# Optimization experiments

Hardware: AMD Instinct MI355X
Metric: run time of the kernel (lower is better)

Reference implementation:

```python
import math
import jax, jax.numpy as jnp
from jax import lax

D_MODEL = 1024
BATCH = 8
SEQ = 8192
DEPTH = 1
DEC_BATCH = 8
DEC_SEQ = 2048

D_SSM = D_MODEL // 2
SSM_GROUP = 16
N_SSM_GROUPS = D_SSM // SSM_GROUP
SSM_STATE = 64
D_HYENA = D_MODEL - D_SSM
HYENA_ORDER = 2
HYENA_SHORT = 3
HYENA_BANDS = 8
HYENA_POS_DIM = 1 + 2 * HYENA_BANDS
HYENA_FILTER_HIDDEN = 64
HYENA_TIME_SCALE = 4096.0
HYENA_MAX_PERIOD = 10000.0
N_FILTERS = HYENA_ORDER * 2 * D_HYENA
D_IN = D_SSM + (HYENA_ORDER + 1) * D_HYENA
D_FF = 128 * math.ceil(8 * D_MODEL / 3 / 128)
LN_EPS = 1e-5
RMS_EPS = 1e-6
FILTER_EPS = 1e-6
DEEPNORM_ALPHA = (2.0 * DEPTH) ** 0.25
DEEPNORM_BETA = (8.0 * DEPTH) ** -0.25


F32 = jnp.float32


def _layer_norm(x, g, b):
    xf = x.astype(F32)
    mu = jnp.mean(xf, axis=-1, keepdims=True)
    xc = xf - mu
    var = jnp.mean(xc * xc, axis=-1, keepdims=True)
    return (xc * lax.rsqrt(var + LN_EPS) * g.astype(F32) + b.astype(F32)).astype(x.dtype)


def _rms_norm(x, g, dtype):
    xf = x.astype(F32)
    ms = jnp.mean(xf * xf, axis=-1, keepdims=True)
    return (xf * lax.rsqrt(ms + RMS_EPS) * g.astype(F32)).astype(dtype)


def _swiglu(x, w_gate, w_up, w_down):
    return (jax.nn.silu(x @ w_gate) * (x @ w_up)) @ w_down


def _ffn_sublayer(x, w_gate, w_up, w_down, ln_g, ln_b):
    return _layer_norm(DEEPNORM_ALPHA * x + 0.5 * _swiglu(x, w_gate, w_up, w_down), ln_g, ln_b)


def _short_conv(x, w, b):
    L = x.shape[1]
    pad = HYENA_SHORT // 2
    xp = jnp.pad(x, ((0, 0), (pad, pad), (0, 0)))
    y = b
    for j in range(HYENA_SHORT):
        y = y + xp[:, j:j + L] * w[j]
    return y


def _complex_linear_combine(e1, e2):
    a1r, a1i, b1r, b1i = e1
    a2r, a2i, b2r, b2i = e2
    ar = a2r * a1r - a2i * a1i
    ai = a2r * a1i + a2i * a1r
    br = a2r * b1r - a2i * b1i + b2r
    bi = a2r * b1i + a2i * b1r + b2i
    return ar, ai, br, bi


def _s5_discretize(lam_re, lam_im, log_step, b_re, b_im):
    step = jnp.exp(log_step)[:, None]
    mag = jnp.exp(lam_re * step)
    ar = mag * jnp.cos(lam_im * step)
    ai = mag * jnp.sin(lam_im * step)
    nr = ar - 1.0
    ni = ai
    den = lam_re * lam_re + lam_im * lam_im
    qr = (nr * lam_re + ni * lam_im) / den
    qi = (ni * lam_re - nr * lam_im) / den
    bbr = qr[..., None] * b_re - qi[..., None] * b_im
    bbi = qr[..., None] * b_im + qi[..., None] * b_re
    return ar, ai, bbr, bbi


def _s5_scan(u, ar, ai, bbr, bbi, c_re, c_im, reverse):
    L = u.shape[0]
    bur = jnp.einsum('lgh,gph->lgp', u, bbr)
    bui = jnp.einsum('lgh,gph->lgp', u, bbi)
    a_r = jnp.broadcast_to(ar, (L,) + ar.shape)
    a_i = jnp.broadcast_to(ai, (L,) + ai.shape)
    _, _, hr, hi = lax.associative_scan(_complex_linear_combine, (a_r, a_i, bur, bui),
                                        reverse=reverse, axis=0)
    return jnp.einsum('lgp,ghp->lgh', hr, c_re) - jnp.einsum('lgp,ghp->lgh', hi, c_im)


def _s5_mixer(u, lam_re, lam_im, log_step, b_re, b_im, c_re, c_im, d):
    nb, L, _ = u.shape
    ug = u.astype(F32).reshape(nb, L, N_SSM_GROUPS, SSM_GROUP)
    lam_re, lam_im, log_step = lam_re.astype(F32), lam_im.astype(F32), log_step.astype(F32)
    b_re, b_im, c_re, c_im = b_re.astype(F32), b_im.astype(F32), c_re.astype(F32), c_im.astype(F32)
    d = d.astype(F32)
    fwd = _s5_discretize(lam_re[0], lam_im[0], log_step[0], b_re[0], b_im[0])
    bwd = _s5_discretize(lam_re[1], lam_im[1], log_step[1], b_re[1], b_im[1])

    def one_sequence(us):
        yf = _s5_scan(us, *fwd, c_re[0], c_im[0], False)
        yb = _s5_scan(us, *bwd, c_re[1], c_im[1], True)
        return yf + yb + d * us

    y = lax.map(one_sequence, ug)
    return y.reshape(nb, L, D_SSM)


def _hyena_filter_spectrum(L, w1, b1, w2, b2, w3, sin_freq, log_decay):
    w1, b1, w2, b2, w3 = (a.astype(F32) for a in (w1, b1, w2, b2, w3))
    sin_freq, log_decay = sin_freq.astype(F32), log_decay.astype(F32)
    t = jnp.arange(L, dtype=F32)
    t_lin = t / HYENA_TIME_SCALE
    omega = jnp.exp(-math.log(HYENA_MAX_PERIOD) * jnp.arange(HYENA_BANDS, dtype=F32) / HYENA_BANDS)
    ang = t[:, None] * omega[None, :]
    feats = jnp.concatenate([t_lin[:, None], jnp.sin(ang), jnp.cos(ang)], axis=-1)
    hdn = jnp.sin(sin_freq[0] * (feats @ w1 + b1))
    hdn = jnp.sin(sin_freq[1] * (hdn @ w2 + b2))
    filt = (hdn @ w3) * jnp.exp(-t_lin[:, None] * jnp.exp(log_decay)[None, :])
    filt = filt.reshape(L, HYENA_ORDER, 2, D_HYENA)
    fwd = filt[:, :, 0]
    bwd = filt[:, :, 1]
    k = jnp.concatenate([fwd, jnp.zeros((1, HYENA_ORDER, D_HYENA), F32), bwd[:0:-1]], axis=0)
    k = k / (jnp.sum(jnp.abs(k), axis=0, keepdims=True) + FILTER_EPS)
    return jnp.fft.rfft(k, axis=0)


def _hyena_mixer(v, gates, k_f, bias):
    L = v.shape[1]
    n = 2 * L
    z = v
    for o in range(HYENA_ORDER):
        zf = jnp.fft.rfft(z, n=n, axis=1)
        y = jnp.fft.irfft(zf * k_f[None, :, o], n=n, axis=1)[:, :L]
        z = gates[o] * (y + bias[o] * z)
    return z


def _mixing_sublayer(h, w_in,
                     ssm_lam_re, ssm_lam_im, ssm_log_step, ssm_b_re, ssm_b_im, ssm_c_re, ssm_c_im,
                     ssm_d, ssm_glu_w, ssm_glu_b, ssm_norm_g,
                     hy_short_w, hy_short_b, hy_filt_w1, hy_filt_b1, hy_filt_w2, hy_filt_b2,
                     hy_filt_w3, hy_sin_freq, hy_log_decay, hy_bias, hy_norm_g, w_out):
    proj = h @ w_in
    u = proj[..., :D_SSM]
    hy = _short_conv(proj[..., D_SSM:], hy_short_w, hy_short_b).astype(F32)
    v = hy[..., :D_HYENA]
    gates = [hy[..., D_HYENA * (o + 1):D_HYENA * (o + 2)] for o in range(HYENA_ORDER)]

    y_ssm = _s5_mixer(u, ssm_lam_re, ssm_lam_im, ssm_log_step, ssm_b_re, ssm_b_im,
                      ssm_c_re, ssm_c_im, ssm_d)
    g = jax.nn.gelu(y_ssm)
    y_ssm = g * jax.nn.sigmoid(g @ ssm_glu_w.astype(F32) + ssm_glu_b.astype(F32))

    k_f = _hyena_filter_spectrum(h.shape[1], hy_filt_w1, hy_filt_b1, hy_filt_w2, hy_filt_b2,
                                 hy_filt_w3, hy_sin_freq, hy_log_decay)
    y_hy = _hyena_mixer(v, gates, k_f, hy_bias.astype(F32))

    mixed = jnp.concatenate([_rms_norm(y_ssm, ssm_norm_g, h.dtype),
                             _rms_norm(y_hy, hy_norm_g, h.dtype)], axis=-1)
    return mixed @ w_out


def _run_trunk(x, ffn1_w_gate, ffn1_w_up, ffn1_w_down, ln1_g, ln1_b, w_in,
               ssm_lam_re, ssm_lam_im, ssm_log_step, ssm_b_re, ssm_b_im, ssm_c_re, ssm_c_im,
               ssm_d, ssm_glu_w, ssm_glu_b, ssm_norm_g,
               hy_short_w, hy_short_b, hy_filt_w1, hy_filt_b1, hy_filt_w2, hy_filt_b2, hy_filt_w3,
               hy_sin_freq, hy_log_decay, hy_bias, hy_norm_g, w_out, ln2_g, ln2_b,
               ffn2_w_gate, ffn2_w_up, ffn2_w_down, ln3_g, ln3_b):
    for l in range(DEPTH):
        x = _ffn_sublayer(x, ffn1_w_gate[l], ffn1_w_up[l], ffn1_w_down[l], ln1_g[l], ln1_b[l])
        mix = _mixing_sublayer(x, w_in[l],
                               ssm_lam_re[l], ssm_lam_im[l], ssm_log_step[l], ssm_b_re[l], ssm_b_im[l],
                               ssm_c_re[l], ssm_c_im[l], ssm_d[l], ssm_glu_w[l], ssm_glu_b[l], ssm_norm_g[l],
                               hy_short_w[l], hy_short_b[l], hy_filt_w1[l], hy_filt_b1[l], hy_filt_w2[l],
                               hy_filt_b2[l], hy_filt_w3[l], hy_sin_freq[l], hy_log_decay[l], hy_bias[l],
                               hy_norm_g[l], w_out[l])
        x = _layer_norm(DEEPNORM_ALPHA * x + mix, ln2_g[l], ln2_b[l])
        x = _ffn_sublayer(x, ffn2_w_gate[l], ffn2_w_up[l], ffn2_w_down[l], ln3_g[l], ln3_b[l])
    return x


def setup_inputs(seed: int = 0) -> dict:
    key = jax.random.key(seed)
    ks = iter(jax.random.split(key, 48))
    nrm = lambda shape, scale: scale * jax.random.normal(next(ks), shape, F32)
    G, H, P = N_SSM_GROUPS, SSM_GROUP, SSM_STATE
    Dp = DEPTH

    x_prompt = jax.random.normal(next(ks), (BATCH, SEQ, D_MODEL), F32)
    x_sample = jax.random.normal(next(ks), (DEC_BATCH, DEC_SEQ, D_MODEL), F32)

    ffn1_w_gate = nrm((Dp, D_MODEL, D_FF), D_MODEL ** -0.5)
    ffn1_w_up = nrm((Dp, D_MODEL, D_FF), D_MODEL ** -0.5)
    ffn1_w_down = nrm((Dp, D_FF, D_MODEL), DEEPNORM_BETA * D_FF ** -0.5)
    ln1_g = 1.0 + nrm((Dp, D_MODEL), 0.02)
    ln1_b = nrm((Dp, D_MODEL), 0.02)

    w_in = nrm((Dp, D_MODEL, D_IN), D_MODEL ** -0.5)

    ssm_lam_re = -0.5 + nrm((Dp, 2, G, P), 0.01)
    ssm_lam_im = jnp.pi * jnp.arange(P, dtype=F32) + nrm((Dp, 2, G, P), 0.01)
    ssm_log_step = jax.random.uniform(next(ks), (Dp, 2, G), F32, math.log(1e-3), math.log(1e-1))
    ssm_b_re = nrm((Dp, 2, G, P, H), (2.0 * H) ** -0.5)
    ssm_b_im = nrm((Dp, 2, G, P, H), (2.0 * H) ** -0.5)
    ssm_c_re = nrm((Dp, 2, G, H, P), (2.0 * P) ** -0.5)
    ssm_c_im = nrm((Dp, 2, G, H, P), (2.0 * P) ** -0.5)
    ssm_d = nrm((Dp, G, H), 1.0)
    ssm_glu_w = nrm((Dp, D_SSM, D_SSM), D_SSM ** -0.5)
    ssm_glu_b = nrm((Dp, D_SSM), 0.02)
    ssm_norm_g = 1.0 + nrm((Dp, D_SSM), 0.02)

    hy_short_w = nrm((Dp, HYENA_SHORT, (HYENA_ORDER + 1) * D_HYENA), HYENA_SHORT ** -0.5)
    hy_short_b = nrm((Dp, (HYENA_ORDER + 1) * D_HYENA), 0.02)
# ... rest of the reference not shown
```

## Files before the change

kernel.hip:

```cpp
#include <hip/hip_runtime.h>
#include <hip/hip_cooperative_groups.h>
#include <cstdio>
#include <cstdint>
namespace cg = cooperative_groups;

#define LAS __attribute__((address_space(3)))
typedef unsigned short bf16_t;
typedef short bf16x8 __attribute__((ext_vector_type(8)));
typedef float f32x4 __attribute__((ext_vector_type(4)));
typedef float f32x2 __attribute__((ext_vector_type(2)));
typedef float f32x16 __attribute__((ext_vector_type(16)));
typedef unsigned u32x4 __attribute__((ext_vector_type(4)));
typedef unsigned u32x2 __attribute__((ext_vector_type(2)));
struct __attribute__((packed, aligned(4))) U4A4 { unsigned x, y, z, w; };

constexpr int MP = 65536, MS = 16384, MT = 81920, DM = 1024, FF = 2816, DIN = 2048;
constexpr int LP = 8192, LS = 2048;
constexpr int NCHUNK = MT / 16;
constexpr float ALPHA = 1.189207115002721f;
constexpr float LN_EPS = 1e-5f, RMS_EPS = 1e-6f, FILTER_EPS = 1e-6f;
constexpr int NTHREADS = 512, NWAVES = 8;
constexpr int LDS_BYTES = 147456;

constexpr size_t MiB = 1u << 20;
constexpr size_t WS_WGU1 = 0 * MiB, WS_WD1 = 12 * MiB, WS_WIN = 18 * MiB, WS_WGLU = 22 * MiB, WS_WOUT = 23 * MiB, WS_WGU2 = 25 * MiB, WS_WD2 = 36 * MiB;
constexpr size_t WS_WEND = 42 * MiB, WS_WMAT = 46 * MiB, WS_SCAN = 54 * MiB, WS_PART = 55 * MiB  ;
constexpr size_t WS_XB = 58 * MiB;
constexpr size_t WS_H = 218 * MiB;
constexpr size_t WS_YHY = 658 * MiB;
constexpr size_t WS_FRAW = 738 * MiB;
constexpr size_t WS_FP = 802 * MiB;
constexpr size_t WS_FS = 868 * MiB;
constexpr size_t WS_END = 886 * MiB;

__device__ __forceinline__ unsigned f2bf(float f) { unsigned u = __builtin_bit_cast(unsigned, f); return (u + 0x7fffu + ((u >> 16) & 1u)) >> 16; }
__device__ __forceinline__ unsigned pk2(float lo, float hi) { unsigned r; asm("v_cvt_pk_bf16_f32 %0, %1, %2" : "=v"(r) : "v"(lo), "v"(hi)); return r; }
__device__ __forceinline__ float bf_lo(unsigned u) { return __builtin_bit_cast(float, u << 16); }
__device__ __forceinline__ float bf_hi(unsigned u) { return __builtin_bit_cast(float, u & 0xffff0000u); }
__device__ __forceinline__ float bf2f(bf16_t h) { return __builtin_bit_cast(float, (unsigned)h << 16); }
__device__ __forceinline__ float wave_sum(float v) {
#pragma unroll
    for (int o = 1; o < 64; o <<= 1) v += __shfl_xor(v, o);
    return v;
}
#define LDS_WAIT() asm volatile("s_waitcnt lgkmcnt(0)" ::: "memory")

namespace pg8 {
constexpr int BM = 256, BK = 64, HALF = 128, HTB = HALF * BK * 2, NXCD = 8, WGM = 8;
__device__ __forceinline__ int lds_byte(int r, int c) { const int st = (r >> 4) * 2 + (c >> 5), rr = r & 15, cc = c & 31, ob = rr * 64 + cc * 2; return st * 1024 + (ob ^ (((ob >> 9) & 1) << 5)); }
__device__ __forceinline__ void stage_rc(int b, int& R, int& C) { const int st = b / 1024, sb = b % 1024, swz = sb ^ (((sb >> 9) & 1) << 5); R = (st >> 1) * 16 + swz / 64; C = (st & 1) * 32 + (swz % 64) / 2; }
__device__ __forceinline__ int perm32(int rho) { const int n = rho >> 4, i = rho & 15; return 8 * (i >> 2) + 4 * n + (i & 3); }
struct Unit { int pm, pn; };
struct Gemm { const bf16_t* A; const bf16_t* Bt; int K, lda, ldb; };
struct StaticOrder {
    int nM, nN, nwg, G, c;
    __device__ void init(int M, int N, int G_, int c_) { nM = M / BM; nN = N / BM; nwg = nM * nN; G = G_; c = c_; }
// ... 120 lines not shown
#pragma unroll
                    for (int j = 0; j < 4; ++j) { const float gt = acc[ai][0][m][n][j], up = acc[ai][1][m][n][j]; o[n][j] = gt * sigmoidf(gt) * up; }
                *gp<u32x4>(H, off0 + (unsigned)((ai * HALF + m * 16) * FF) * 2u) = pack8(o[0], o[1]);
            }
    }
};
struct EpiResid {
    const float* x0; const float* x1; float* out; float s;
    __device__ __forceinline__ void operator()(const Acc& acc, const Unit& u, int wr, int wc, int fr, int fq) const {
        const int row0 = u.pm * BM + wr * 64 + fr, col0 = u.pn * BM + wc * 32 + 8 * fq;
        const bool lo = u.pm * BM < MP;
        const float* xb = lo ? x0 : x1;
        const unsigned xoff0 = (unsigned)((lo ? row0 : row0 - MP) * DM + col0) * 4u, ooff0 = (unsigned)(row0 * DM + col0) * 4u;
#pragma unroll
        for (int ai = 0; ai < 2; ++ai)
#pragma unroll
            for (int m = 0; m < 4; ++m) {
                const unsigned d = (unsigned)((ai * HALF + m * 16) * DM) * 4u;
#pragma unroll
                for (int bj = 0; bj < 2; ++bj) {
                    const f32x4 a = *gp<const f32x4>(xb, xoff0 + d + bj * HALF * 4), b = *gp<const f32x4>(xb, xoff0 + d + bj * HALF * 4 + 16);
                    *gp<f32x4>(out, ooff0 + d + bj * HALF * 4) = a * ALPHA + acc[ai][bj][m][0] * s;
                    *gp<f32x4>(out, ooff0 + d + bj * HALF * 4 + 16) = b * ALPHA + acc[ai][bj][m][1] * s;
                }
            }
    }
};
struct EpiWin {
    bf16_t* UEXT; bf16_t* PHY;
    __device__ __forceinline__ void operator()(const Acc& acc, const Unit& u, int wr, int wc, int fr, int fq) const {
        const int row0 = u.pm * BM + wr * 64 + fr, col0 = u.pn * BM + wc * 32 + 8 * fq;
        if (u.pn < 2) {
#pragma unroll
            for (int ai = 0; ai < 2; ++ai)
#pragma unroll
                for (int m = 0; m < 4; ++m) {
                    const int row = row0 + ai * HALF + m * 16, chunk = row >> 4, tl = row & 15;
#pragma unroll
                    for (int bj = 0; bj < 2; ++bj) { const int c0 = col0 + bj * HALF, g = c0 >> 4, h0 = c0 & 15;
                        *gp<u32x4>(UEXT, (unsigned)((g * NCHUNK + chunk) * 512 + tl * 16 + h0) * 2u) = pack8(acc[ai][bj][m][0], acc[ai][bj][m][1]); }
                }
        } else {
            const unsigned off0 = (unsigned)((col0 - 512) * MT + row0) * 2u;
#pragma unroll
            for (int bj = 0; bj < 2; ++bj)
#pragma unroll
// ... 210 lines not shown
    int ty, r = it;
    if (r < 1024) ty = 0; else { ty = 1; r -= 1024; }
    const int ntc = ty ? 4 : 16;
    const int tch = r % ntc; r /= ntc; const int ctile = r & 15; r >>= 4; const int dir = r & 1, o = r >> 1;
    const int L = ty ? LS : LP, RLEN = 2 * L + 64, C0 = L + 32, np = ty ? 64 : 256;
    const int cc = lane & 31, half = lane >> 5, c = ctile * 32 + cc, n = o * 1024 + dir * 512 + c;
    const float* PART = (const float*)(P.ws + WS_PART); const float* FRAW = (const float*)(P.ws + WS_FRAW);
    float s = 0.f;
    for (int i = 0; i < np; ++i) s += PART[(size_t)i * 2048 + o * 1024 + c] + PART[(size_t)i * 2048 + o * 1024 + 512 + c];
    const float inv = 1.0f / (s + FILTER_EPS);
    bf16_t* F = (bf16_t*)(P.ws + (ty ? WS_FS : WS_FP));
    for (int tt0 = tch * 512; tt0 < tch * 512 + 512; tt0 += 64) {
#pragma unroll 8
        for (int i = 0; i < 32; ++i) { const int tl = 2 * i + half; scr[tl * 33 + cc] = FRAW[(size_t)(tt0 + tl) * 2048 + n] * inv; }
        LDS_WAIT();
        const int t = tt0 + lane; const int idx = dir ? C0 + t : C0 - t; const bool wr = !(dir && t == 0);
        for (int c2 = 0; c2 < 32; ++c2) { const bf16_t v = (bf16_t)f2bf(scr[lane * 33 + c2]); bf16_t* dst = F + (size_t)(o * 512 + ctile * 32 + c2) * (2 * RLEN);
            if (wr) { dst[idx] = v; dst[RLEN + idx - 1] = v; } }
        LDS_WAIT();
    }
}
constexpr int N_FNORM_ITEMS = 1024 + 256;

__device__ __forceinline__ void ln_rows(float* X, bf16_t* XB, const float* gam, const float* bet, int gw, int ngw, int lane, bool wb) {
    f32x4 gv[4], bv[4];
#pragma unroll
    for (int j = 0; j < 4; ++j) { gv[j] = *(const f32x4*)(gam + 4 * lane + 256 * j); bv[j] = *(const f32x4*)(bet + 4 * lane + 256 * j); }
    for (int m = gw; m < MT; m += ngw) {
        float* xr = X + (size_t)m * DM + 4 * lane; f32x4 v[4]; float s = 0.f;
#pragma unroll
        for (int j = 0; j < 4; ++j) { v[j] = *(const f32x4*)(xr + 256 * j); s += (v[j][0] + v[j][1]) + (v[j][2] + v[j][3]); }
        const float mean = wave_sum(s) * (1.f / DM); float s2 = 0.f;
#pragma unroll
        for (int j = 0; j < 4; ++j) { v[j] = v[j] - mean; s2 += (v[j][0] * v[j][0] + v[j][1] * v[j][1]) + (v[j][2] * v[j][2] + v[j][3] * v[j][3]); }
        const float rstd = 1.f / sqrtf(wave_sum(s2) * (1.f / DM) + LN_EPS);
#pragma unroll
        for (int j = 0; j < 4; ++j) { const f32x4 o = v[j] * rstd * gv[j] + bv[j]; *(f32x4*)(xr + 256 * j) = o;
            if (wb) { u32x2 w; w.x = pk2(o[0], o[1]); w.y = pk2(o[2], o[3]); *(u32x2*)(XB + (size_t)m * DM + 4 * lane + 256 * j) = w; } }
    }
}

constexpr int ZERO_OFF = 131072;
#ifndef RING
#define RING 4
#endif
__device__ __forceinline__ u32x4 ld_filt(const bf16_t* p) { const U4A4 v = *(const U4A4*)p; u32x4 w; w.x = v.x; w.y = v.y; w.z = v.z; w.w = v.w; return w; }

constexpr int ZB = 4096;
template <int NB>
__device__ __forceinline__ void hyena_unit(LAS unsigned char* lds, const Params& P, int c, int ty) {
    constexpr int L = NB * 32, NT = NB / 32, RLEN = 2 * L + 64, C0 = L + 32, BPW = NB / 8, ZBYTES = NB * 8 * 64;
    constexpr int HB = 2;
    int tid_ = threadIdx.x; asm volatile("" : "+v"(tid_));
    const int tid = tid_, wave = __builtin_amdgcn_readfirstlane(tid >> 6), lane = tid & 63, n = lane & 31, hh = lane >> 5;
    const int tb = ty ? MP : 0;
    const bf16_t* PHY = (const bf16_t*)(P.ws + WS_H + 160 * MiB);
    bf16_t* YHY = (bf16_t*)(P.ws + WS_YHY);
    const bf16_t* FILT = (const bf16_t*)(P.ws + (ty ? WS_FS : WS_FP));
    const float* sw = P.in[I_HSW]; const float* sb = P.in[I_HSB];
    LAS unsigned char* Z = lds + ZB;
    {
        const bf16_t* pv = PHY + (size_t)c * MT + tb;
        const float w0 = sw[c], w1 = sw[1536 + c], w2 = sw[3072 + c], bb = sb[c];
        if (tid < 224) *(LAS u32x4*)(lds + ZB - 3584 + tid * 16) = (u32x4){0u, 0u, 0u, 0u};
        else if (tid < 448) *(LAS u32x4*)(lds + ZB + ZBYTES + (tid - 224) * 16) = (u32x4){0u, 0u, 0u, 0u};
#pragma unroll 4
        for (int ci = tid; ci < L; ci += NTHREADS) {
            const int b = ci / (L / 8), t0 = (ci % (L / 8)) * 8;
            const bf16_t* p = pv + (size_t)b * L + t0;
            const u32x4 raw = *(const u32x4*)p;
            float x[10];
            x[0] = t0 > 0 ? bf2f(p[-1]) : 0.f; x[9] = (t0 + 8 < L) ? bf2f(p[8]) : 0.f;
            x[1] = bf_lo(raw.x); x[2] = bf_hi(raw.x); x[3] = bf_lo(raw.y); x[4] = bf_hi(raw.y); x[5] = bf_lo(raw.z); x[6] = bf_hi(raw.z); x[7] = bf_lo(raw.w); x[8] = bf_hi(raw.w);
            float v[8];
#pragma unroll
            for (int e = 0; e < 8; ++e) v[e] = bb + w0 * x[e] + w1 * x[e + 1] + w2 * x[e + 2];
            u32x4 o; o.x = pk2(v[0], v[1]); o.y = pk2(v[2], v[3]); o.z = pk2(v[4], v[5]); o.w = pk2(v[6], v[7]);
            const int row = (t0 >> 5) * 8 + b, chunk = (t0 & 31) >> 3;
            *(LAS u32x4*)(Z + row * 64 + ((chunk ^ ((row >> 2) & 3)) << 4)) = o;
        }
    }
    __syncthreads();
    const int i_lo = wave * BPW;
    const int swE = (n >> 2) & 3, swO = ((n >> 2) + 2) & 3;
    const int offE0 = n * 64 + ((hh ^ swE) << 4), offE1 = n * 64 + (((2 + hh) ^ swE) << 4);
    const int offO0 = n * 64 + ((hh ^ swO) << 4), offO1 = n * 64 + (((2 + hh) ^ swO) << 4);
#pragma unroll 1
    for (int o = 0; o < 2; ++o) {
        const bf16_t* R0 = FILT + (size_t)(o * 512 + c) * (2 * RLEN);
        const int rl = ((n & 1) * (RLEN - 1) + (C0 - n + 8 * hh)) * 2;
        f32x16 acc[NT];
#pragma unroll
        for (int T = 0; T < NT; ++T)
#pragma unroll
            for (int e = 0; e < 16; ++e) acc[T][e] = 0.f;
        const int d0 = i_lo - (NB - 1); constexpr int nd = NB + BPW - 1;
        u32x4 ring[RING][2];
#pragma unroll
        for (int u = 0; u < RING; ++u) { ring[u][0] = ld_filt(gp<const bf16_t>(R0, (unsigned)(rl - 64 * (d0 + u)))); ring[u][1] = ld_filt(gp<const bf16_t>(R0, (unsigned)(rl - 64 * (d0 + u) + 32))); }
#define HY_ROTATE(dd) const bf16x8 A0 = __builtin_bit_cast(bf16x8, ring[0][0]), A1 = __builtin_bit_cast(bf16x8, ring[0][1]); _Pragma("unroll") for (int u = 0; u + 1 < RING; ++u) { ring[u][0] = ring[u + 1][0]; ring[u][1] = ring[u + 1][1]; } \
        if ((dd) + RING < nd) { ring[RING - 1][0] = ld_filt(gp<const bf16_t>(R0, (unsigned)(rl - 64 * (d0 + (dd) + RING)))); ring[RING - 1][1] = ld_filt(gp<const bf16_t>(R0, (unsigned)(rl - 64 * (d0 + (dd) + RING) + 32))); }
#define HY_EDGE(dd) { HY_ROTATE(dd) const int jb = i_lo - (d0 + (dd)); const int base0 = jb * 512 + ((jb & 1) ? offO0 : offE0), base1 = jb * 512 + ((jb & 1) ? offO1 : offE1); \
        _Pragma("unroll") for (int bi = 0; bi < NT / HB; ++bi) { const int j0 = jb + 4 * HB * bi; if (j0 > -4 * HB && j0 < NB) { bf16x8 be[2 * HB]; \
            _Pragma("unroll") for (int q = 0; q < HB; ++q) { be[2 * q] = *(const LAS bf16x8*)(Z + base0 + (bi * HB + q) * 2048); be[2 * q + 1] = *(const LAS bf16x8*)(Z + base1 + (bi * HB + q) * 2048); } \
            _Pragma("unroll") for (int q = 0; q < HB; ++q) acc[bi * HB + q] = __builtin_amdgcn_mfma_f32_32x32x16_bf16(A0, be[2 * q], acc[bi * HB + q], 0, 0, 0); \
            _Pragma("unroll") for (int q = 0; q < HB; ++q) acc[bi * HB + q] = __builtin_amdgcn_mfma_f32_32x32x16_bf16(A1, be[2 * q + 1], acc[bi * HB + q], 0, 0, 0); } } }
#pragma unroll 1
        for (int dd = 0; dd < BPW - 1; ++dd) HY_EDGE(dd)
        {
            constexpr int NBATCH = NT / HB;
            bf16x8 Bq[2][2 * HB];
#define HY_BASES(jb_) const int base0 = (jb_) * 512 + (((jb_) & 1) ? offO0 : offE0), base1 = (jb_) * 512 + (((jb_) & 1) ? offO1 : offE1)
#define HY_READ(buf, bi) _Pragma("unroll") for (int q = 0; q < HB; ++q) { Bq[buf][2 * q] = *(const LAS bf16x8*)(Z + base0 + ((bi) * HB + q) * 2048); Bq[buf][2 * q + 1] = *(const LAS bf16x8*)(Z + base1 + ((bi) * HB + q) * 2048); }
            { HY_BASES(i_lo - (d0 + BPW - 1)); HY_READ(0, 0) }
#pragma unroll 1
            for (int dd = BPW - 1; dd < NB; ++dd) {
                HY_ROTATE(dd)
                const int jb = i_lo - (d0 + dd);
#pragma unroll
                for (int bi = 0; bi < NBATCH; ++bi) {
                    if (bi + 1 < NBATCH) { HY_BASES(jb); HY_READ((bi + 1) & 1, bi + 1) }
                    else if (dd + 1 < NB) { HY_BASES(jb - 1); HY_READ((bi + 1) & 1, 0) }
#pragma unroll
                    for (int q = 0; q < HB; ++q) acc[bi * HB + q] = __builtin_amdgcn_mfma_f32_32x32x16_bf16(A0, Bq[bi & 1][2 * q], acc[bi * HB + q], 0, 0, 0);
#pragma unroll
                    for (int q = 0; q < HB; ++q) acc[bi * HB + q] = __builtin_amdgcn_mfma_f32_32x32x16_bf16(A1, Bq[bi & 1][2 * q + 1], acc[bi * HB + q], 0, 0, 0);
                }
                if constexpr (NBATCH & 1) {
#pragma unroll
                    for (int q = 0; q < 2 * HB; ++q) Bq[0][q] = Bq[1][q];
                }
            }
#undef HY_READ
#undef HY_BASES
        }
#pragma unroll 1
        for (int dd = NB; dd < nd; ++dd) HY_EDGE(dd)
#undef HY_EDGE
#undef HY_ROTATE
        __syncthreads();
        {
            int l3 = threadIdx.x; asm volatile("" : "+v"(l3));
            const int n3 = l3 & 31, h3 = (l3 >> 5) & 1;
            const int gch = 512 * (o + 1) + c;
            const bf16_t* pg = PHY + (size_t)gch * MT + tb;
            bf16_t* py = YHY + (size_t)c * MT + tb;
            const float w0 = sw[gch], w1 = sw[1536 + gch], w2 = sw[3072 + gch], bb = sb[gch];
            const float hb = P.in[I_HBIAS][o * 512 + c];
            const int b = n3 & 7;
            u32x2 graw[2][4]; float gxm[2][4], gxp[2][4];
#define HY_GLOAD(buf, T_) { const int ib_ = i_lo + 4 * (T_) + (n3 >> 3); _Pragma("unroll") for (int rg = 0; rg < 4; ++rg) { const int t = 32 * ib_ + 8 * rg + 4 * h3; const unsigned go = (unsigned)(b * L + t) * 2u; \
                graw[buf][rg] = *gp<const u32x2>(pg, go); gxm[buf][rg] = t > 0 ? bf2f(*gp<const bf16_t>(pg, go - 2u)) : 0.f; gxp[buf][rg] = (t + 4 < L) ? bf2f(*gp<const bf16_t>(pg, go + 8u)) : 0.f; } }
            HY_GLOAD(0, 0)
#pragma unroll
            for (int T = 0; T < NT; ++T) {
                const int ib = i_lo + 4 * T + (n3 >> 3), row = ib * 8 + b;
                if (T + 1 < NT) HY_GLOAD((T + 1) & 1, T + 1)
#pragma unroll
                for (int rg = 0; rg < 4; ++rg) {
                    const int t = 32 * ib + 8 * rg + 4 * h3;
                    const unsigned go = (unsigned)(b * L + t) * 2u;
                    const u32x2 raw = graw[T & 1][rg];
// ... 30 lines not shown
    LAS unsigned char* lds = (LAS unsigned char*)lds_raw;
    cg::grid_group grid = cg::this_grid();
    const int G = gridDim.x, bx = blockIdx.x, NGW = G * NWAVES;

    PH(16) { FRESH(); for (int it = bx; it < 256; it += G) filt_raw_item((LAS float*)lds, P, it, tid); }
    PH(17) { FRESH(); for (int g = bx; g < 32; g += G) s5_mats((LAS float*)lds, P, g, tid); }
    PH(0) { FRESH();
        LAS float* scr = (LAS float*)(lds + wave * 16384);
        for (int it = gw; it < N_TRANSPOSE_ITEMS; it += NGW) transpose_job(P, it, scr, lane);
        bf16_t* XB = (bf16_t*)(ws + WS_XB);
        for (int m = gw; m < MT; m += NGW) {
            const float* xr = (m < MP ? P.in[I_XP] + (size_t)m * DM : P.in[I_XS] + (size_t)(m - MP) * DM) + 4 * lane;
#pragma unroll
            for (int j = 0; j < 4; ++j) { const f32x4 v = *(const f32x4*)(xr + 256 * j); u32x2 w; w.x = pk2(v[0], v[1]); w.y = pk2(v[2], v[3]); *(u32x2*)(XB + (size_t)m * DM + 4 * lane + 256 * j) = w; }
        }
    }
    grid.sync();
    PH(1) { FRESH(); pg8::Gemm g{(bf16_t*)(ws + WS_XB), (const bf16_t*)(ws + WS_WGU1), DM, DM, DM}; pg8::StaticOrder So; So.init(MT, 2 * FF, G, bx); pg8::EpiSwiGLU E{(bf16_t*)(ws + WS_H)};
      pg8::gemm_phase<pg8::EpiSwiGLU, pg8::StaticOrder, true>(lds, g, So, E); }
    grid.sync();
    PH(2) { FRESH(); pg8::Gemm g{(bf16_t*)(ws + WS_H), (const bf16_t*)(ws + WS_WD1), FF, FF, FF}; pg8::StaticOrder So; So.init(MT, DM, G, bx); pg8::EpiResid E{P.in[I_XP], P.in[I_XS], P.out, 0.5f};
      pg8::gemm_phase<pg8::EpiResid, pg8::StaticOrder, true>(lds, g, So, E); }
    grid.sync();
    PH(3) { FRESH(); ln_rows(P.out, (bf16_t*)(ws + WS_XB), P.in[I_LN1G], P.in[I_LN1B], gw, NGW, lane, true); }
    PH(18) { FRESH(); LAS float* scr = (LAS float*)(lds + wave * 16384);
      for (int it = gw; it < N_FNORM_ITEMS; it += NGW) filt_norm_item(P, it, scr, lane); }
    grid.sync();
    PH(4) { FRESH(); pg8::Gemm g{(bf16_t*)(ws + WS_XB), (const bf16_t*)(ws + WS_WIN), DM, DM, DM}; pg8::StaticOrder So; So.init(MT, DIN, G, bx); pg8::EpiWin E{(bf16_t*)(ws + WS_H), (bf16_t*)(ws + WS_H + 160 * MiB)};
      pg8::gemm_phase<pg8::EpiWin, pg8::StaticOrder, true>(lds, g, So, E); }
    grid.sync();
    PH(5) { FRESH(); pg8::Gemm g{(bf16_t*)(ws + WS_H), (const bf16_t*)(ws + WS_WEND), 256, 512, 256}; pg8::GroupOrder So{G, bx}; pg8::EpiS E{(float*)(ws + WS_XB)};
      pg8::gemm_phase<pg8::EpiS, pg8::GroupOrder, true>(lds, g, So, E); }
    grid.sync();
    PH(6) { FRESH();
        const float* A16 = (const float*)(ws + WS_SCAN); const float* S = (const float*)(ws + WS_XB); bf16_t* UEXT = (bf16_t*)(ws + WS_H);
        for (int id = wave * G + bx; id < 1024; id += NGW) {
            const int ty = id >> 9, rest = id & 511, b = rest >> 6, g = (rest >> 1) & 31, dir = rest & 1;
            const int NC = ty ? 128 : 512, cbase = ty ? 4096 + b * 128 : b * 512;
            const float ar = A16[((g * 2 + dir) * 64 + lane) * 2], ai = A16[((g * 2 + dir) * 64 + lane) * 2 + 1];
            const f32x2* Sp = (const f32x2*)(S + (size_t)(g * NCHUNK + cbase) * 256 + dir * 128) + lane;
            unsigned* Hp = (unsigned*)(UEXT + (size_t)(g * NCHUNK + cbase) * 512 + 256 + dir * 128) + lane;
            float hr = 0.f, hi = 0.f;
            for (int c0 = 0; c0 < NC; c0 += 8) {
                f32x2 s[8];
#pragma unroll
                for (int k = 0; k < 8; ++k) { const int ci = dir ? NC - 1 - (c0 + k) : c0 + k; s[k] = Sp[(size_t)ci * 128]; }
#pragma unroll
                for (int k = 0; k < 8; ++k) { const int ci = dir ? NC - 1 - (c0 + k) : c0 + k; Hp[(size_t)ci * 256] = pk2(hr, hi);
                    const float nr = ar * hr - ai * hi + s[k][0], ni = ar * hi + ai * hr + s[k][1]; hr = nr; hi = ni; }
            }
        }
    }
    grid.sync();
    PH(7) { FRESH(); pg8::Gemm g{(bf16_t*)(ws + WS_H), (const bf16_t*)(ws + WS_WMAT), 512, 512, 512}; pg8::GroupOrder So{G, bx}; pg8::EpiY E{(bf16_t*)(ws + WS_XB)};
      pg8::gemm_phase<pg8::EpiY, pg8::GroupOrder, true>(lds, g, So, E); }
    grid.sync();
    PH(8) { FRESH(); pg8::Gemm g{(bf16_t*)(ws + WS_XB), (const bf16_t*)(ws + WS_WGLU), 512, 512, 512}; pg8::StaticOrder So; So.init(MT, 512, G, bx); pg8::EpiGLU E{(bf16_t*)(ws + WS_XB), P.in[I_GLUB], (bf16_t*)(ws + WS_XB + 80 * MiB)};
      pg8::gemm_phase<pg8::EpiGLU, pg8::StaticOrder, true>(lds, g, So, E); }
    PH(9) {
#pragma unroll 1
        for (int u = bx; u < 512; u += G) hyena_unit<256>(lds, P, u, 0);
#pragma unroll 1
        for (int u = bx; u < 512; u += G) hyena_unit<64>(lds, P, u, 1);
    }
    grid.sync();
    PH(10) { FRESH();
        const float* sng = P.in[I_SNG]; const float* hng = P.in[I_HNG];
        const bf16_t* YHY = (const bf16_t*)(ws + WS_YHY); const bf16_t* YSSM = (const bf16_t*)(ws + WS_XB + 80 * MiB); bf16_t* MIXED = (bf16_t*)(ws + WS_H);
        LAS unsigned* tile = (LAS unsigned*)lds;
        for (int tl = bx; tl < MT / 64; tl += G) {
            const int tok0 = tl * 64;
            for (int ci = tid; ci < 512 * 8; ci += NTHREADS) { const int c = ci >> 3, q = ci & 7; const u32x4 v = *(const u32x4*)(YHY + (size_t)c * MT + tok0 + q * 8);
                tile[c * 33 + q * 4 + 0] = v.x; tile[c * 33 + q * 4 + 1] = v.y; tile[c * 33 + q * 4 + 2] = v.z; tile[c * 33 + q * 4 + 3] = v.w; }
            for (int r = 0; r < 8; ++r) { const int tok = tok0 + wave * 8 + r;
                const u32x4 v = *(const u32x4*)(YSSM + (size_t)tok * 512 + 8 * lane);
                float x[8] = {bf_lo(v.x), bf_hi(v.x), bf_lo(v.y), bf_hi(v.y), bf_lo(v.z), bf_hi(v.z), bf_lo(v.w), bf_hi(v.w)}; float ss = 0.f;
#pragma unroll
                for (int e = 0; e < 8; ++e) ss += x[e] * x[e];
                const float sc = 1.f / sqrtf(wave_sum(ss) * (1.f / 512.f) + RMS_EPS);
                const f32x4 g0 = *(const f32x4*)(sng + 8 * lane), g1 = *(const f32x4*)(sng + 8 * lane + 4);
                u32x4 w; w.x = pk2(x[0] * sc * g0[0], x[1] * sc * g0[1]); w.y = pk2(x[2] * sc * g0[2], x[3] * sc * g0[3]); w.z = pk2(x[4] * sc * g1[0], x[5] * sc * g1[1]); w.w = pk2(x[6] * sc * g1[2], x[7] * sc * g1[3]);
                *(u32x4*)(MIXED + (size_t)tok * DM + 8 * lane) = w; }
            __syncthreads();
            for (int r = 0; r < 4; ++r) { const int tp = wave * 4 + r; float xa[8], xb[8], sa = 0.f, sb2 = 0.f;
#pragma unroll
                for (int k = 0; k < 8; ++k) { const unsigned v = tile[(lane + 64 * k) * 33 + tp]; xa[k] = bf_lo(v); xb[k] = bf_hi(v); sa += xa[k] * xa[k]; sb2 += xb[k] * xb[k]; }
                const float sca = 1.f / sqrtf(wave_sum(sa) * (1.f / 512.f) + RMS_EPS), scb = 1.f / sqrtf(wave_sum(sb2) * (1.f / 512.f) + RMS_EPS);
                bf16_t* oa = MIXED + (size_t)(tok0 + 2 * tp) * DM + 512; bf16_t* ob = oa + DM;
#pragma unroll
                for (int k = 0; k < 8; ++k) { const float gg = hng[lane + 64 * k]; const unsigned pr = pk2(xa[k] * sca * gg, xb[k] * scb * gg); oa[lane + 64 * k] = (bf16_t)(pr & 0xffffu); ob[lane + 64 * k] = (bf16_t)(pr >> 16); } }
            __syncthreads();
        }
    }
    grid.sync();
    PH(11) { FRESH(); pg8::Gemm g{(bf16_t*)(ws + WS_H), (const bf16_t*)(ws + WS_WOUT), DM, DM, DM}; pg8::StaticOrder So; So.init(MT, DM, G, bx); pg8::EpiResid E{P.out, P.out + (size_t)MP * DM, P.out, 1.0f};
      pg8::gemm_phase<pg8::EpiResid, pg8::StaticOrder, true>(lds, g, So, E); }
    grid.sync();
    PH(12) { FRESH(); ln_rows(P.out, (bf16_t*)(ws + WS_XB), P.in[I_LN2G], P.in[I_LN2B], gw, NGW, lane, true); }
    grid.sync();
    PH(13) { FRESH(); pg8::Gemm g{(bf16_t*)(ws + WS_XB), (const bf16_t*)(ws + WS_WGU2), DM, DM, DM}; pg8::StaticOrder So; So.init(MT, 2 * FF, G, bx); pg8::EpiSwiGLU E{(bf16_t*)(ws + WS_H)};
      pg8::gemm_phase<pg8::EpiSwiGLU, pg8::StaticOrder, true>(lds, g, So, E); }
    grid.sync();
    PH(14) { FRESH(); pg8::Gemm g{(bf16_t*)(ws + WS_H), (const bf16_t*)(ws + WS_WD2), FF, FF, FF}; pg8::StaticOrder So; So.init(MT, DM, G, bx); pg8::EpiResid E{P.out, P.out + (size_t)MP * DM, P.out, 0.5f};
      pg8::gemm_phase<pg8::EpiResid, pg8::StaticOrder, true>(lds, g, So, E); }
    grid.sync();
    PH(15) { FRESH(); ln_rows(P.out, (bf16_t*)(ws + WS_XB), P.in[I_LN3G], P.in[I_LN3B], gw, NGW, lane, false); }
}

extern "C" void kernel_launch(void* const* d_in, const int* in_sizes, int n_in, void* d_out, int out_size, void* d_ws, size_t ws_size, hipStream_t stream) {
    static int grid = 0;
    if (grid == 0) {
        if (n_in != 38 || out_size != MT * DM || ws_size < WS_END) { fprintf(stderr, "kernel_launch: unexpected problem: n_in %d out %d ws %zu (need %zu)\n", n_in, out_size, ws_size, (size_t)WS_END); grid = -1; return; }
        int dev = 0, cus = 0, per_cu = 0;
        hipGetDevice(&dev);
        hipDeviceGetAttribute(&cus, hipDeviceAttributeMultiprocessorCount, dev);
        hipFuncSetAttribute((const void*)mega_fwd, hipFuncAttributeMaxDynamicSharedMemorySize, LDS_BYTES);
        hipOccupancyMaxActiveBlocksPerMultiprocessor(&per_cu, (const void*)mega_fwd, NTHREADS, LDS_BYTES);
        if (per_cu < 1) { fprintf(stderr, "kernel_launch: occupancy query says %d blocks per CU\n", per_cu); per_cu = 1; }
        (void)hipGetLastError();
        grid = cus * per_cu;
        fprintf(stderr, "kernel_launch: grid %d (cus %d x %d)\n", grid, cus, per_cu);
    }
    if (grid < 0) return;
    Params p{};
    for (int i = 0; i < 38; ++i) p.in[i] = (const float*)d_in[i];
    p.out = (float*)d_out; p.ws = (unsigned char*)d_ws;
    void* args[] = {&p};
    hipError_t e = hipLaunchCooperativeKernel((const void*)mega_fwd, dim3(grid), dim3(NTHREADS), args, LDS_BYTES, stream);
    if (e != hipSuccess) fprintf(stderr, "cooperative launch failed: %s (grid %d)\n", hipGetErrorString(e), grid);
// ... 2 lines not shown
```

Baseline: 5.826 ms.

## Defer LayerNorm fp32 write into residual epilogues, restructure hyena ring and scan prefetch

LN1 and LN2 no longer write the normalized fp32 activations back. They store per-row mean and rstd plus the bf16 copy, and the following residual GEMM epilogue recomputes the normalized value from the raw pre-norm fp32 row before adding the scaled accumulator. This removes one full fp32 write pass per LayerNorm. The hyena convolution loop is reorganised into 4-way unrolled groups with a fixed register ring, sched barriers and an optional larger HB batch, and the SSM chunk scan double-buffers its state loads in 16-element blocks. These changes add complexity, register pressure and a small extra stats buffer.

```diff
diff --git a/kernel.hip b/kernel.hip
--- a/kernel.hip
+++ b/kernel.hip
@@ -31,7 +31,8 @@
 constexpr size_t WS_FRAW = 738 * MiB;
 constexpr size_t WS_FP = 802 * MiB;
 constexpr size_t WS_FS = 868 * MiB;
-constexpr size_t WS_END = 886 * MiB;
+constexpr size_t WS_STATS = 886 * MiB;
+constexpr size_t WS_END = 888 * MiB;
 
 __device__ __forceinline__ unsigned f2bf(float f) { unsigned u = __builtin_bit_cast(unsigned, f); return (u + 0x7fffu + ((u >> 16) & 1u)) >> 16; }
 __device__ __forceinline__ unsigned pk2(float lo, float hi) { unsigned r; asm("v_cvt_pk_bf16_f32 %0, %1, %2" : "=v"(r) : "v"(lo), "v"(hi)); return r; }
@@ -198,6 +199,31 @@
                     const f32x4 a = *gp<const f32x4>(xb, xoff0 + d + bj * HALF * 4), b = *gp<const f32x4>(xb, xoff0 + d + bj * HALF * 4 + 16);
                     *gp<f32x4>(out, ooff0 + d + bj * HALF * 4) = a * ALPHA + acc[ai][bj][m][0] * s;
                     *gp<f32x4>(out, ooff0 + d + bj * HALF * 4 + 16) = b * ALPHA + acc[ai][bj][m][1] * s;
+                }
+            }
+    }
+};
+struct EpiResidLN {
+    float* out; const f32x2* stats; const float* gam; const float* bet; float s;
+    __device__ __forceinline__ void operator()(const Acc& acc, const Unit& u, int wr, int wc, int fr, int fq) const {
+        const int row0 = u.pm * BM + wr * 64 + fr, col0 = u.pn * BM + wc * 32 + 8 * fq;
+        const unsigned ooff0 = (unsigned)(row0 * DM + col0) * 4u;
+        f32x4 gv[2][2], bv[2][2];
+#pragma unroll
+        for (int bj = 0; bj < 2; ++bj)
+#pragma unroll
+            for (int n = 0; n < 2; ++n) { gv[bj][n] = *(const f32x4*)(gam + col0 + bj * HALF + 4 * n) * ALPHA; bv[bj][n] = *(const f32x4*)(bet + col0 + bj * HALF + 4 * n) * ALPHA; }
+#pragma unroll
+        for (int ai = 0; ai < 2; ++ai)
+#pragma unroll
+            for (int m = 0; m < 4; ++m) {
+                const unsigned d = (unsigned)((ai * HALF + m * 16) * DM) * 4u;
+                const f32x2 st = *gp<const f32x2>(stats, (unsigned)(row0 + ai * HALF + m * 16) * 8u);
+#pragma unroll
+                for (int bj = 0; bj < 2; ++bj) {
+                    const f32x4 a = *gp<const f32x4>(out, ooff0 + d + bj * HALF * 4), b = *gp<const f32x4>(out, ooff0 + d + bj * HALF * 4 + 16);
+                    *gp<f32x4>(out, ooff0 + d + bj * HALF * 4) = (a - st[0]) * st[1] * gv[bj][0] + bv[bj][0] + acc[ai][bj][m][0] * s;
+                    *gp<f32x4>(out, ooff0 + d + bj * HALF * 4 + 16) = (b - st[0]) * st[1] * gv[bj][1] + bv[bj][1] + acc[ai][bj][m][1] * s;
                 }
             }
     }
@@ -454,7 +480,8 @@
 }
 constexpr int N_FNORM_ITEMS = 1024 + 256;
 
-__device__ __forceinline__ void ln_rows(float* X, bf16_t* XB, const float* gam, const float* bet, int gw, int ngw, int lane, bool wb) {
+template <bool FINAL>
+__device__ __forceinline__ void ln_rows(float* X, bf16_t* XB, f32x2* stats, const float* gam, const float* bet, int gw, int ngw, int lane) {
     f32x4 gv[4], bv[4];
 #pragma unroll
     for (int j = 0; j < 4; ++j) { gv[j] = *(const f32x4*)(gam + 4 * lane + 256 * j); bv[j] = *(const f32x4*)(bet + 4 * lane + 256 * j); }
@@ -466,9 +493,11 @@
 #pragma unroll
         for (int j = 0; j < 4; ++j) { v[j] = v[j] - mean; s2 += (v[j][0] * v[j][0] + v[j][1] * v[j][1]) + (v[j][2] * v[j][2] + v[j][3] * v[j][3]); }
         const float rstd = 1.f / sqrtf(wave_sum(s2) * (1.f / DM) + LN_EPS);
-#pragma unroll
-        for (int j = 0; j < 4; ++j) { const f32x4 o = v[j] * rstd * gv[j] + bv[j]; *(f32x4*)(xr + 256 * j) = o;
-            if (wb) { u32x2 w; w.x = pk2(o[0], o[1]); w.y = pk2(o[2], o[3]); *(u32x2*)(XB + (size_t)m * DM + 4 * lane + 256 * j) = w; } }
+        if (!FINAL && lane == 0) stats[m] = (f32x2){mean, rstd};
+#pragma unroll
+        for (int j = 0; j < 4; ++j) { const f32x4 o = v[j] * rstd * gv[j] + bv[j];
+            if (FINAL) *(f32x4*)(xr + 256 * j) = o;
+            else { u32x2 w; w.x = pk2(o[0], o[1]); w.y = pk2(o[2], o[3]); *(u32x2*)(XB + (size_t)m * DM + 4 * lane + 256 * j) = w; } }
     }
 }
 
@@ -476,13 +505,16 @@
 #ifndef RING
 #define RING 4
 #endif
+#ifndef HBSEL
+#define HBSEL 2
+#endif
 __device__ __forceinline__ u32x4 ld_filt(const bf16_t* p) { const U4A4 v = *(const U4A4*)p; u32x4 w; w.x = v.x; w.y = v.y; w.z = v.z; w.w = v.w; return w; }
 
 constexpr int ZB = 4096;
 template <int NB>
 __device__ __forceinline__ void hyena_unit(LAS unsigned char* lds, const Params& P, int c, int ty) {
     constexpr int L = NB * 32, NT = NB / 32, RLEN = 2 * L + 64, C0 = L + 32, BPW = NB / 8, ZBYTES = NB * 8 * 64;
-    constexpr int HB = 2;
+    constexpr int HB = (NT >= 4 && HBSEL == 4) ? 4 : 2;
     int tid_ = threadIdx.x; asm volatile("" : "+v"(tid_));
     const int tid = tid_, wave = __builtin_amdgcn_readfirstlane(tid >> 6), lane = tid & 63, n = lane & 31, hh = lane >> 5;
     const int tb = ty ? MP : 0;
@@ -527,49 +559,62 @@
 #pragma unroll
             for (int e = 0; e < 16; ++e) acc[T][e] = 0.f;
         const int d0 = i_lo - (NB - 1); constexpr int nd = NB + BPW - 1;
-        u32x4 ring[RING][2];
-#pragma unroll
-        for (int u = 0; u < RING; ++u) { ring[u][0] = ld_filt(gp<const bf16_t>(R0, (unsigned)(rl - 64 * (d0 + u)))); ring[u][1] = ld_filt(gp<const bf16_t>(R0, (unsigned)(rl - 64 * (d0 + u) + 32))); }
-#define HY_ROTATE(dd) const bf16x8 A0 = __builtin_bit_cast(bf16x8, ring[0][0]), A1 = __builtin_bit_cast(bf16x8, ring[0][1]); _Pragma("unroll") for (int u = 0; u + 1 < RING; ++u) { ring[u][0] = ring[u + 1][0]; ring[u][1] = ring[u + 1][1]; } \
-        if ((dd) + RING < nd) { ring[RING - 1][0] = ld_filt(gp<const bf16_t>(R0, (unsigned)(rl - 64 * (d0 + (dd) + RING)))); ring[RING - 1][1] = ld_filt(gp<const bf16_t>(R0, (unsigned)(rl - 64 * (d0 + (dd) + RING) + 32))); }
-#define HY_EDGE(dd) { HY_ROTATE(dd) const int jb = i_lo - (d0 + (dd)); const int base0 = jb * 512 + ((jb & 1) ? offO0 : offE0), base1 = jb * 512 + ((jb & 1) ? offO1 : offE1); \
+        u32x4 ring[4][2];
+#pragma unroll
+        for (int u = 0; u < 4; ++u) { ring[u][0] = ld_filt(gp<const bf16_t>(R0, (unsigned)(rl - 64 * (d0 + u)))); ring[u][1] = ld_filt(gp<const bf16_t>(R0, (unsigned)(rl - 64 * (d0 + u) + 32))); }
+#define HY_A(u) const bf16x8 A0 = __builtin_bit_cast(bf16x8, ring[u][0]), A1 = __builtin_bit_cast(bf16x8, ring[u][1]);
+#define HY_NEXT(u, dd) if ((dd) + 4 < nd) { ring[u][0] = ld_filt(gp<const bf16_t>(R0, (unsigned)(rl - 64 * (d0 + (dd) + 4)))); ring[u][1] = ld_filt(gp<const bf16_t>(R0, (unsigned)(rl - 64 * (d0 + (dd) + 4) + 32))); }
+#define HY_BASES(jb_) const int base0 = (jb_) * 512 + (((jb_) & 1) ? offO0 : offE0), base1 = (jb_) * 512 + (((jb_) & 1) ? offO1 : offE1)
+#define HY_EDGE(u, dd) if ((dd) < nd) { HY_A(u) const int jb = i_lo - (d0 + (dd)); HY_BASES(jb); \
         _Pragma("unroll") for (int bi = 0; bi < NT / HB; ++bi) { const int j0 = jb + 4 * HB * bi; if (j0 > -4 * HB && j0 < NB) { bf16x8 be[2 * HB]; \
             _Pragma("unroll") for (int q = 0; q < HB; ++q) { be[2 * q] = *(const LAS bf16x8*)(Z + base0 + (bi * HB + q) * 2048); be[2 * q + 1] = *(const LAS bf16x8*)(Z + base1 + (bi * HB + q) * 2048); } \
             _Pragma("unroll") for (int q = 0; q < HB; ++q) acc[bi * HB + q] = __builtin_amdgcn_mfma_f32_32x32x16_bf16(A0, be[2 * q], acc[bi * HB + q], 0, 0, 0); \
-            _Pragma("unroll") for (int q = 0; q < HB; ++q) acc[bi * HB + q] = __builtin_amdgcn_mfma_f32_32x32x16_bf16(A1, be[2 * q + 1], acc[bi * HB + q], 0, 0, 0); } } }
+            _Pragma("unroll") for (int q = 0; q < HB; ++q) acc[bi * HB + q] = __builtin_amdgcn_mfma_f32_32x32x16_bf16(A1, be[2 * q + 1], acc[bi * HB + q], 0, 0, 0); } } \
+        HY_NEXT(u, dd) }
 #pragma unroll 1
-        for (int dd = 0; dd < BPW - 1; ++dd) HY_EDGE(dd)
+        for (int dg = 0; dg < BPW; dg += 4) {
+#pragma unroll
+            for (int u = 0; u < 4; ++u) HY_EDGE(u, dg + u)
+        }
         {
             constexpr int NBATCH = NT / HB;
             bf16x8 Bq[2][2 * HB];
-#define HY_BASES(jb_) const int base0 = (jb_) * 512 + (((jb_) & 1) ? offO0 : offE0), base1 = (jb_) * 512 + (((jb_) & 1) ? offO1 : offE1)
 #define HY_READ(buf, bi) _Pragma("unroll") for (int q = 0; q < HB; ++q) { Bq[buf][2 * q] = *(const LAS bf16x8*)(Z + base0 + ((bi) * HB + q) * 2048); Bq[buf][2 * q + 1] = *(const LAS bf16x8*)(Z + base1 + ((bi) * HB + q) * 2048); }
-            { HY_BASES(i_lo - (d0 + BPW - 1)); HY_READ(0, 0) }
+            { HY_BASES(i_lo - (d0 + BPW)); HY_READ(0, 0) }
 #pragma unroll 1
-            for (int dd = BPW - 1; dd < NB; ++dd) {
-                HY_ROTATE(dd)
-                const int jb = i_lo - (d0 + dd);
-#pragma unroll
-                for (int bi = 0; bi < NBATCH; ++bi) {
-                    if (bi + 1 < NBATCH) { HY_BASES(jb); HY_READ((bi + 1) & 1, bi + 1) }
-                    else if (dd + 1 < NB) { HY_BASES(jb - 1); HY_READ((bi + 1) & 1, 0) }
-#pragma unroll
-                    for (int q = 0; q < HB; ++q) acc[bi * HB + q] = __builtin_amdgcn_mfma_f32_32x32x16_bf16(A0, Bq[bi & 1][2 * q], acc[bi * HB + q], 0, 0, 0);
-#pragma unroll
-                    for (int q = 0; q < HB; ++q) acc[bi * HB + q] = __builtin_amdgcn_mfma_f32_32x32x16_bf16(A1, Bq[bi & 1][2 * q + 1], acc[bi * HB + q], 0, 0, 0);
-                }
-                if constexpr (NBATCH & 1) {
-#pragma unroll
-                    for (int q = 0; q < 2 * HB; ++q) Bq[0][q] = Bq[1][q];
+            for (int dg = BPW; dg < NB; dg += 4) {
+#pragma unroll
+                for (int u = 0; u < 4; ++u) {
+                    const int dd = dg + u;
+                    HY_A(u)
+                    const int jb = i_lo - (d0 + dd);
+                    constexpr int pb = (NBATCH & 1) ? 1 : 0;
+#pragma unroll
+                    for (int bi = 0; bi < NBATCH; ++bi) {
+                        const int cur = (bi + pb * u) & 1;
+                        if (bi + 1 < NBATCH) { HY_BASES(jb); HY_READ(cur ^ 1, bi + 1) }
+                        else if (dd + 1 < NB) { HY_BASES(jb - 1); HY_READ(cur ^ 1, 0) }
+                        __builtin_amdgcn_sched_barrier(0);
+#pragma unroll
+                        for (int q = 0; q < HB; ++q) acc[bi * HB + q] = __builtin_amdgcn_mfma_f32_32x32x16_bf16(A0, Bq[cur][2 * q], acc[bi * HB + q], 0, 0, 0);
+#pragma unroll
+                        for (int q = 0; q < HB; ++q) acc[bi * HB + q] = __builtin_amdgcn_mfma_f32_32x32x16_bf16(A1, Bq[cur][2 * q + 1], acc[bi * HB + q], 0, 0, 0);
+                        __builtin_amdgcn_sched_barrier(0);
+                    }
+                    HY_NEXT(u, dd)
                 }
             }
 #undef HY_READ
+        }
+#pragma unroll 1
+        for (int dg = NB; dg < nd; dg += 4) {
+#pragma unroll
+            for (int u = 0; u < 4; ++u) HY_EDGE(u, dg + u)
+        }
+#undef HY_EDGE
 #undef HY_BASES
-        }
-#pragma unroll 1
-        for (int dd = NB; dd < nd; ++dd) HY_EDGE(dd)
-#undef HY_EDGE
-#undef HY_ROTATE
+#undef HY_NEXT
+#undef HY_A
         __syncthreads();
         {
             int l3 = threadIdx.x; asm volatile("" : "+v"(l3));
@@ -646,7 +691,7 @@
     PH(2) { FRESH(); pg8::Gemm g{(bf16_t*)(ws + WS_H), (const bf16_t*)(ws + WS_WD1), FF, FF, FF}; pg8::StaticOrder So; So.init(MT, DM, G, bx); pg8::EpiResid E{P.in[I_XP], P.in[I_XS], P.out, 0.5f};
       pg8::gemm_phase<pg8::EpiResid, pg8::StaticOrder, true>(lds, g, So, E); }
     grid.sync();
-    PH(3) { FRESH(); ln_rows(P.out, (bf16_t*)(ws + WS_XB), P.in[I_LN1G], P.in[I_LN1B], gw, NGW, lane, true); }
+    PH(3) { FRESH(); ln_rows<false>(P.out, (bf16_t*)(ws + WS_XB), (f32x2*)(ws + WS_STATS), P.in[I_LN1G], P.in[I_LN1B], gw, NGW, lane); }
     PH(18) { FRESH(); LAS float* scr = (LAS float*)(lds + wave * 16384);
       for (int it = gw; it < N_FNORM_ITEMS; it += NGW) filt_norm_item(P, it, scr, lane); }
     grid.sync();
@@ -665,14 +710,19 @@
             const f32x2* Sp = (const f32x2*)(S + (size_t)(g * NCHUNK + cbase) * 256 + dir * 128) + lane;
             unsigned* Hp = (unsigned*)(UEXT + (size_t)(g * NCHUNK + cbase) * 512 + 256 + dir * 128) + lane;
             float hr = 0.f, hi = 0.f;
-            for (int c0 = 0; c0 < NC; c0 += 8) {
-                f32x2 s[8];
-#pragma unroll
-                for (int k = 0; k < 8; ++k) { const int ci = dir ? NC - 1 - (c0 + k) : c0 + k; s[k] = Sp[(size_t)ci * 128]; }
-#pragma unroll
-                for (int k = 0; k < 8; ++k) { const int ci = dir ? NC - 1 - (c0 + k) : c0 + k; Hp[(size_t)ci * 256] = pk2(hr, hi);
-                    const float nr = ar * hr - ai * hi + s[k][0], ni = ar * hi + ai * hr + s[k][1]; hr = nr; hi = ni; }
+            f32x2 sa[16], sb[16];
+#define SC_LOAD(buf, c0_) _Pragma("unroll") for (int k = 0; k < 16; ++k) { const int ci = dir ? NC - 1 - ((c0_) + k) : (c0_) + k; buf[k] = Sp[(size_t)ci * 128]; }
+#define SC_STEP(buf, c0_) _Pragma("unroll") for (int k = 0; k < 16; ++k) { const int ci = dir ? NC - 1 - ((c0_) + k) : (c0_) + k; Hp[(size_t)ci * 256] = pk2(hr, hi); \
+                const float nr = ar * hr - ai * hi + buf[k][0], ni = ar * hi + ai * hr + buf[k][1]; hr = nr; hi = ni; }
+            SC_LOAD(sa, 0)
+            for (int c0 = 0; c0 < NC; c0 += 32) {
+                SC_LOAD(sb, c0 + 16)
+                SC_STEP(sa, c0)
+                if (c0 + 32 < NC) { SC_LOAD(sa, c0 + 32) }
+                SC_STEP(sb, c0 + 16)
             }
+#undef SC_LOAD
+#undef SC_STEP
         }
     }
     grid.sync();
@@ -717,18 +767,18 @@
         }
     }
     grid.sync();
-    PH(11) { FRESH(); pg8::Gemm g{(bf16_t*)(ws + WS_H), (const bf16_t*)(ws + WS_WOUT), DM, DM, DM}; pg8::StaticOrder So; So.init(MT, DM, G, bx); pg8::EpiResid E{P.out, P.out + (size_t)MP * DM, P.out, 1.0f};
-      pg8::gemm_phase<pg8::EpiResid, pg8::StaticOrder, true>(lds, g, So, E); }
-    grid.sync();
-    PH(12) { FRESH(); ln_rows(P.out, (bf16_t*)(ws + WS_XB), P.in[I_LN2G], P.in[I_LN2B], gw, NGW, lane, true); }
+    PH(11) { FRESH(); pg8::Gemm g{(bf16_t*)(ws + WS_H), (const bf16_t*)(ws + WS_WOUT), DM, DM, DM}; pg8::StaticOrder So; So.init(MT, DM, G, bx); pg8::EpiResidLN E{P.out, (const f32x2*)(ws + WS_STATS), P.in[I_LN1G], P.in[I_LN1B], 1.0f};
+      pg8::gemm_phase<pg8::EpiResidLN, pg8::StaticOrder, true>(lds, g, So, E); }
+    grid.sync();
+    PH(12) { FRESH(); ln_rows<false>(P.out, (bf16_t*)(ws + WS_XB), (f32x2*)(ws + WS_STATS) + MT, P.in[I_LN2G], P.in[I_LN2B], gw, NGW, lane); }
     grid.sync();
     PH(13) { FRESH(); pg8::Gemm g{(bf16_t*)(ws + WS_XB), (const bf16_t*)(ws + WS_WGU2), DM, DM, DM}; pg8::StaticOrder So; So.init(MT, 2 * FF, G, bx); pg8::EpiSwiGLU E{(bf16_t*)(ws + WS_H)};
       pg8::gemm_phase<pg8::EpiSwiGLU, pg8::StaticOrder, true>(lds, g, So, E); }
     grid.sync();
-    PH(14) { FRESH(); pg8::Gemm g{(bf16_t*)(ws + WS_H), (const bf16_t*)(ws + WS_WD2), FF, FF, FF}; pg8::StaticOrder So; So.init(MT, DM, G, bx); pg8::EpiResid E{P.out, P.out + (size_t)MP * DM, P.out, 0.5f};
-      pg8::gemm_phase<pg8::EpiResid, pg8::StaticOrder, true>(lds, g, So, E); }
-    grid.sync();
-    PH(15) { FRESH(); ln_rows(P.out, (bf16_t*)(ws + WS_XB), P.in[I_LN3G], P.in[I_LN3B], gw, NGW, lane, false); }
+    PH(14) { FRESH(); pg8::Gemm g{(bf16_t*)(ws + WS_H), (const bf16_t*)(ws + WS_WD2), FF, FF, FF}; pg8::StaticOrder So; So.init(MT, DM, G, bx); pg8::EpiResidLN E{P.out, (const f32x2*)(ws + WS_STATS) + MT, P.in[I_LN2G], P.in[I_LN2B], 0.5f};
+      pg8::gemm_phase<pg8::EpiResidLN, pg8::StaticOrder, true>(lds, g, So, E); }
+    grid.sync();
+    PH(15) { FRESH(); ln_rows<true>(P.out, nullptr, nullptr, P.in[I_LN3G], P.in[I_LN3B], gw, NGW, lane); }
 }
 
 extern "C" void kernel_launch(void* const* d_in, const int* in_sizes, int n_in, void* d_out, int out_size, void* d_ws, size_t ws_size, hipStream_t stream) {
```

After: 5.697 ms. 2.2% less time.
